# Kernel optimization log

Hardware: AMD Instinct MI355X
Metric: run time of the kernel (lower is better)

Reference implementation:

```python
"""One inference step of a 2-layer hybrid decoder trunk with parallel head groups (Hymba-style).

Every layer: x + W_out( concat[ GLA group , Retention group ] ) where both groups read the same
RMSNorm(x) through ONE combined input projection whose columns are partitioned into
  GLA:       q (4x64), k (4x64), v (4x128), silu gate (512), low-rank forget-gate input (16)
  Retention: q (4x64), k (4x64), v (4x128), silu gate (512)
GLA: S_t = diag(alpha_t) S_{t-1} + k_t^T v_t, o_t = q_t S_t, alpha_t = sigmoid(W2 W1 x_t + b)^(1/16).
Retention: S_t = gamma_h S_{t-1} + k_t^T v_t, o_t = q_t S_t, gamma_h = 1 - 2^(-5-h), rotary q/k.
Each branch output is normalised per head (RMSNorm for GLA, GroupNorm for retention), multiplied by
SiLU(gate), concatenated and sent through one output projection. Final RMSNorm at the end.

Inputs:
  x_prompt  (BATCH, SEQ, D_MODEL)           positions 0..SEQ-1, zero initial state
  x_sample  (DEC_BATCH, DEC_SEQ, D_MODEL)   positions PAST_LEN..PAST_LEN+DEC_SEQ-1
  state_gla (DEPTH, DEC_BATCH, GLA_HEADS, GLA_DK, GLA_DV)  GLA recurrent matrix state after PAST_LEN tokens
  state_ret (DEPTH, DEC_BATCH, RET_HEADS, RET_DK, RET_DV)  retention recurrent state after PAST_LEN tokens
  weights (stacked over DEPTH) and final norm gain.
Returns (y_prompt, y_sample, gla_state_prompt, ret_state_prompt, gla_state_sample, ret_state_sample):
  y_prompt          (BATCH, SEQ, D_MODEL)
  y_sample          (DEC_BATCH, DEC_SEQ, D_MODEL)
  gla_state_prompt  (DEPTH, BATCH, GLA_HEADS, GLA_DK, GLA_DV)
  ret_state_prompt  (DEPTH, BATCH, RET_HEADS, RET_DK, RET_DV)
  gla_state_sample  (DEPTH, DEC_BATCH, GLA_HEADS, GLA_DK, GLA_DV)
  ret_state_sample  (DEPTH, DEC_BATCH, RET_HEADS, RET_DK, RET_DV)
"""
import jax, jax.numpy as jnp
from jax import lax
import numpy as np

D_MODEL = 1024
BATCH = 8
SEQ = 2048
DEPTH = 2
DEC_BATCH = 128
DEC_SEQ = 1
PAST_LEN = 16384

MIX_WIDTH = D_MODEL
GLA_WIDTH = MIX_WIDTH // 2
RET_WIDTH = MIX_WIDTH - GLA_WIDTH
GLA_HEADS = 4
GLA_DV = GLA_WIDTH // GLA_HEADS
GLA_DK = GLA_DV // 2
GLA_RANK = 16
GLA_GATE_TAU = 16.0
RET_HEADS = 4
RET_DV = RET_WIDTH // RET_HEADS
RET_DK = RET_DV // 2
IN_COLS = (2 * GLA_HEADS * GLA_DK + 2 * GLA_WIDTH + GLA_RANK
           + 2 * RET_HEADS * RET_DK + 2 * RET_WIDTH)
CHUNK = 64
ROPE_BASE = 10000.0
EPS = 1e-6
GN_EPS = 1e-5


F32 = jnp.float32


def _rmsnorm(x, w):
    xf = x.astype(F32)
    y = xf * lax.rsqrt(jnp.mean(xf * xf, axis=-1, keepdims=True) + EPS) * w.astype(F32)
    return y.astype(x.dtype)


def _split_cols(z):
    sizes = (GLA_HEADS * GLA_DK, GLA_HEADS * GLA_DK, GLA_WIDTH, GLA_WIDTH, GLA_RANK,
             RET_HEADS * RET_DK, RET_HEADS * RET_DK, RET_WIDTH, RET_WIDTH)
    offs = np.cumsum(sizes)[:-1].tolist()
    return jnp.split(z, offs, axis=-1)


def _rope(x, pos):
    half = x.shape[-1] // 2
    inv = ROPE_BASE ** (-jnp.arange(half, dtype=F32) / half)
    ang = pos.astype(F32)[:, None] * inv[None, :]
    cos = jnp.cos(ang)[:, None, :]
    sin = jnp.sin(ang)[:, None, :]
    x1, x2 = x[..., :half], x[..., half:]
    return jnp.concatenate([x1 * cos - x2 * sin, x1 * sin + x2 * cos], axis=-1)


def _ret_log_gamma():
    return jnp.log(1.0 - jnp.power(2.0, -5.0 - jnp.arange(RET_HEADS, dtype=F32)))


def _to_chunks(a):
    b, t, h, d = a.shape
    return a.reshape(b, t // CHUNK, CHUNK, h, d).transpose(1, 0, 3, 2, 4)


def _from_chunks(o):
    n, b, h, c, d = o.shape
    return o.transpose(1, 0, 3, 2, 4).reshape(b, n * c, h, d)


def _gla_chunked(q, k, v, la, s0):
    mask = jnp.tril(jnp.ones((CHUNK, CHUNK), dtype=bool))

    def step(s, xs):
        qc, kc, vc, lc = xs
        b = jnp.cumsum(lc, axis=2)
        qd = qc * jnp.exp(b)
        kd = kc * jnp.exp(-b)
        att = jnp.where(mask, jnp.einsum('bhtk,bhsk->bhts', qd, kd), 0.0)
        o = jnp.einsum('bhts,bhsv->bhtv', att, vc) + jnp.einsum('bhtk,bhkv->bhtv', qd, s)
        b_last = b[:, :, -1:, :]
        s_new = (jnp.exp(b_last[:, :, 0, :])[..., None] * s
                 + jnp.einsum('bhsk,bhsv->bhkv', kc * jnp.exp(b_last - b), vc))
        return s_new, o

    s, o = lax.scan(step, s0, (_to_chunks(q), _to_chunks(k), _to_chunks(v), _to_chunks(la)))
    return _from_chunks(o), s


def _gla_recurrent(q, k, v, la, s0):
    def step(s, xs):
        qt, kt, vt, lt = xs
        s = jnp.exp(lt)[..., None] * s + kt[..., None] * vt[..., None, :]
        return s, jnp.einsum('bhk,bhkv->bhv', qt, s)

    s, o = lax.scan(step, s0, (q.swapaxes(0, 1), k.swapaxes(0, 1), v.swapaxes(0, 1), la.swapaxes(0, 1)))
    return o.swapaxes(0, 1), s


def _ret_chunked(q, k, v, s0):
    lg = _ret_log_gamma()
    idx = jnp.arange(CHUNK, dtype=F32)
    rel = idx[:, None] - idx[None, :]
    dmat = jnp.where(rel >= 0, jnp.exp(lg[:, None, None] * jnp.maximum(rel, 0.0)), 0.0)
    q_dec = jnp.exp(lg[:, None] * (idx + 1.0)[None, :])[None, :, :, None]
    k_dec = jnp.exp(lg[:, None] * (CHUNK - 1.0 - idx)[None, :])[None, :, :, None]
    chunk_dec = jnp.exp(lg * CHUNK)[None, :, None, None]

    def step(s, xs):
        qc, kc, vc = xs
        att = jnp.einsum('bhtk,bhsk->bhts', qc, kc) * dmat[None]
        o = jnp.einsum('bhts,bhsv->bhtv', att, vc) + jnp.einsum('bhtk,bhkv->bhtv', qc * q_dec, s)
        s_new = chunk_dec * s + jnp.einsum('bhsk,bhsv->bhkv', kc * k_dec, vc)
        return s_new, o

    s, o = lax.scan(step, s0, (_to_chunks(q), _to_chunks(k), _to_chunks(v)))
    return _from_chunks(o), s


def _ret_recurrent(q, k, v, s0):
    gamma = jnp.exp(_ret_log_gamma())[None, :, None, None]

    def step(s, xs):
        qt, kt, vt = xs
        s = gamma * s + kt[..., None] * vt[..., None, :]
        return s, jnp.einsum('bhk,bhkv->bhv', qt, s)

    s, o = lax.scan(step, s0, (q.swapaxes(0, 1), k.swapaxes(0, 1), v.swapaxes(0, 1)))
    return o.swapaxes(0, 1), s


def _layer(x, pos, s_gla, s_ret, norm_w, w_in, gla_w2, gla_b, gla_norm_w,
           ret_norm_w, ret_norm_b, w_out, chunked):
    B, T, _ = x.shape
    h = _rmsnorm(x, norm_w)
    z = jnp.einsum('btd,dc->btc', h, w_in).astype(F32)
    gq, gk, gv, gg, glr, rq, rk, rv, rg = _split_cols(z)
    q_a = gq.reshape(B, T, GLA_HEADS, GLA_DK) * (GLA_DK ** -0.5)
    k_a = gk.reshape(B, T, GLA_HEADS, GLA_DK)
    v_a = gv.reshape(B, T, GLA_HEADS, GLA_DV)
    la = (jax.nn.log_sigmoid(glr @ gla_w2.astype(F32) + gla_b.astype(F32)) / GLA_GATE_TAU
          ).reshape(B, T, GLA_HEADS, GLA_DK)
    q_b = _rope(rq.reshape(B, T, RET_HEADS, RET_DK), pos)
    k_b = _rope(rk.reshape(B, T, RET_HEADS, RET_DK), pos) * (RET_DK ** -0.5)
    v_b = rv.reshape(B, T, RET_HEADS, RET_DV)
    if chunked:
        o_a, s_gla_new = _gla_chunked(q_a, k_a, v_a, la, s_gla)
        o_b, s_ret_new = _ret_chunked(q_b, k_b, v_b, s_ret)
    else:
        o_a, s_gla_new = _gla_recurrent(q_a, k_a, v_a, la, s_gla)
        o_b, s_ret_new = _ret_recurrent(q_b, k_b, v_b, s_ret)
    o_a = o_a * lax.rsqrt(jnp.mean(o_a * o_a, axis=-1, keepdims=True) + EPS) * gla_norm_w.astype(F32)
    o_a = o_a.reshape(B, T, GLA_WIDTH) * jax.nn.silu(gg)
    mu = jnp.mean(o_b, axis=-1, keepdims=True)
    var = jnp.mean(jnp.square(o_b - mu), axis=-1, keepdims=True)
    o_b = ((o_b - mu) * lax.rsqrt(var + GN_EPS)).reshape(B, T, RET_WIDTH)
    o_b = (o_b * ret_norm_w.astype(F32) + ret_norm_b.astype(F32)) * jax.nn.silu(rg)
    mixed = jnp.concatenate([o_a, o_b], axis=-1).astype(x.dtype)
    y = x + jnp.einsum('btc,cd->btd', mixed, w_out)
    return y, s_gla_new, s_ret_new


def setup_inputs(seed: int = 0) -> dict:
    key = jax.random.key(seed)
    ks = jax.random.split(key, 14)
    nrm = jax.random.normal
    return {
        'x_prompt': nrm(ks[0], (BATCH, SEQ, D_MODEL), F32),
        'x_sample': nrm(ks[1], (DEC_BATCH, DEC_SEQ, D_MODEL), F32),
        'state_gla': nrm(ks[2], (DEPTH, DEC_BATCH, GLA_HEADS, GLA_DK, GLA_DV), F32),
        'state_ret': nrm(ks[3], (DEPTH, DEC_BATCH, RET_HEADS, RET_DK, RET_DV), F32),
        'norm_w': 1.0 + 0.05 * nrm(ks[4], (DEPTH, D_MODEL), F32),
        'w_in': nrm(ks[5], (DEPTH, D_MODEL, IN_COLS), F32) * D_MODEL ** -0.5,
        'gla_w2': nrm(ks[6], (DEPTH, GLA_RANK, GLA_HEADS * GLA_DK), F32) * GLA_RANK ** -0.5,
        'gla_b': 0.1 * nrm(ks[7], (DEPTH, GLA_HEADS * GLA_DK), F32),
        'gla_norm_w': 1.0 + 0.05 * nrm(ks[8], (DEPTH, GLA_DV), F32),
        'ret_norm_w': 1.0 + 0.05 * nrm(ks[9], (DEPTH, RET_WIDTH), F32),
        'ret_norm_b': 0.02 * nrm(ks[10], (DEPTH, RET_WIDTH), F32),
        'w_out': nrm(ks[11], (DEPTH, MIX_WIDTH, D_MODEL), F32) * MIX_WIDTH ** -0.5,
        'final_norm_w': 1.0 + 0.05 * nrm(ks[12], (D_MODEL,), F32),
    }


def reference(x_prompt, x_sample, state_gla, state_ret, norm_w, w_in, gla_w2, gla_b,
              gla_norm_w, ret_norm_w, ret_norm_b, w_out, final_norm_w):
    bp, tp, _ = x_prompt.shape
    bs, ts, _ = x_sample.shape
    pos_p = jnp.arange(tp, dtype=jnp.int32)
    pos_s = PAST_LEN + jnp.arange(ts, dtype=jnp.int32)
    hp, hs = x_prompt, x_sample
    gla_p, ret_p, gla_s, ret_s = [], [], [], []
    for l in range(DEPTH):
        w = (norm_w[l], w_in[l], gla_w2[l], gla_b[l], gla_norm_w[l], ret_norm_w[l], ret_norm_b[l], w_out[l])
        z_gla = jnp.zeros((bp, GLA_HEADS, GLA_DK, GLA_DV), F32)
        z_ret = jnp.zeros((bp, RET_HEADS, RET_DK, RET_DV), F32)
        hp, sg, sr = _layer(hp, pos_p, z_gla, z_ret, *w, chunked=True)
        gla_p.append(sg)
        ret_p.append(sr)
        hs, sg, sr = _layer(hs, pos_s, state_gla[l].astype(F32), state_ret[l].astype(F32), *w, chunked=False)
        gla_s.append(sg)
        ret_s.append(sr)
    y_prompt = _rmsnorm(hp, final_norm_w)
    y_sample = _rmsnorm(hs, final_norm_w)
    gla_state_prompt = jnp.stack(gla_p).astype(state_gla.dtype)
    ret_state_prompt = jnp.stack(ret_p).astype(state_ret.dtype)
    gla_state_sample = jnp.stack(gla_s).astype(state_gla.dtype)
    ret_state_sample = jnp.stack(ret_s).astype(state_ret.dtype)
    return (y_prompt, y_sample, gla_state_prompt, ret_state_prompt, gla_state_sample, ret_state_sample)
```

## Files before the change

kernel.hip:

```cpp
#include <hip/hip_runtime.h>
#include <cstdio>
#include <cstdint>

#ifndef P2_FAST
#define P2_FAST 1
#endif
#ifndef MK_ONE_LAUNCH
#define MK_ONE_LAUNCH 1
#endif

namespace pg8 {
#define PG8_LAS __attribute__((address_space(3)))
typedef unsigned short bf16_t;
typedef short bf16x8 __attribute__((ext_vector_type(8)));
typedef float f32x4 __attribute__((ext_vector_type(4)));
typedef unsigned u32x4 __attribute__((ext_vector_type(4)));
constexpr int BM = 256, BK = 64, HALF = 128, HTB = HALF * BK * 2, STAGE_BYTES = 8 * HTB, NXCD = 8, WGM = 8;

__host__ __device__ __forceinline__ int lds_byte(int r, int c) { const int st = (r >> 4) * 2 + (c >> 5), rr = r & 15, cc = c & 31, ob = rr * 64 + cc * 2; return st * 1024 + (ob ^ (((ob >> 9) & 1) << 5)); }
__host__ __device__ __forceinline__ void stage_rc(int b, int& R, int& C) { const int st = b / 1024, sb = b % 1024, swz = sb ^ (((sb >> 9) & 1) << 5); R = (st >> 1) * 16 + swz / 64; C = (st & 1) * 32 + (swz % 64) / 2; }
__host__ __device__ __forceinline__ int perm32(int rho) { const int n = rho >> 4, i = rho & 15; return 8 * (i >> 2) + 4 * n + (i & 3); }

struct Unit { int pm, pn; };
struct Gemm { const bf16_t* A; const bf16_t* Bt; int M, N, K; };

struct StaticOrder {
    int nM, nN, nwg, G, c;
    __host__ __device__ void init(int M, int N, int G_, int c_) { nM = M / BM; nN = N / BM; nwg = nM * nN; G = G_; c = c_; }
    __host__ __device__ bool next(int i, Unit& u) const {
        const long L = (long)i * G + c; if (L >= nwg) return false;
        int wgid = (int)L; { const int q = nwg / NXCD, r = nwg % NXCD, xcd = wgid % NXCD, off = wgid / NXCD; wgid = (xcd < r ? xcd * (q + 1) : r * (q + 1) + (xcd - r) * q) + off; }
        const int nig = WGM * nN, gid = wgid / nig, fm = gid * WGM, gsz = (nM - fm) < WGM ? (nM - fm) : WGM;
        u.pm = fm + ((wgid % nig) % gsz); u.pn = (wgid % nig) / gsz; return true;
    }
    __device__ __forceinline__ void a_ready(const Unit&) const {}
    __device__ __forceinline__ void done(const Unit&) const {}
};

__device__ __forceinline__ unsigned cvt_pk_bf16(float lo, float hi) { unsigned r; asm volatile("v_cvt_pk_bf16_f32 %0, %1, %2" : "=v"(r) : "v"(lo), "v"(hi)); return r; }

struct EpiBf16 {
    static constexpr bool PERM = true, AFTER_DRAIN = false;
    bf16_t* O; int ldc;
    __device__ __forceinline__ void operator()(const f32x4 (&acc)[2][2][4][2], const Unit& u, int wr, int wc, int fr, int fq) const {
        const int row0 = u.pm * BM + wr * 64 + fr; const int col0 = u.pn * BM + wc * 32 + 8 * fq;
#pragma unroll
        for (int ai = 0; ai < 2; ++ai)
#pragma unroll
            for (int m = 0; m < 4; ++m) { bf16_t* rowp = O + (size_t)(row0 + ai * HALF + m * 16) * ldc + col0;
#pragma unroll
                for (int bj = 0; bj < 2; ++bj) { const f32x4 v0 = acc[ai][bj][m][0], v1 = acc[ai][bj][m][1];
                    u32x4 w; w.x = cvt_pk_bf16(v0[0], v0[1]); w.y = cvt_pk_bf16(v0[2], v0[3]); w.z = cvt_pk_bf16(v1[0], v1[1]); w.w = cvt_pk_bf16(v1[2], v1[3]);
                    *(u32x4*)(rowp + bj * HALF) = w; } }
    }
};
struct EpiResid {
// ... 364 lines not shown
        __syncthreads();
        if (tid < nb) { float s = 0.f, s2 = 0.f;
            for (int d = 0; d < 128; ++d) { const float o = ob[tid * 128 + ((d + tid) & 127)]; s += o; s2 += o * o; }
            if (gla) { st[tid * 2] = 0.f; st[tid * 2 + 1] = 1.f / sqrtf(s2 * (1.f / 128.f) + EPS); }
            else { const float mu = s * (1.f / 128.f); float var = 0.f;
                for (int d = 0; d < 128; ++d) { const float o = ob[tid * 128 + ((d + tid) & 127)] - mu; var += o * o; }
                st[tid * 2] = mu; st[tid * 2 + 1] = 1.f / sqrtf(var * (1.f / 128.f) + GN_EPS); } }
        __syncthreads();
        for (int e = tid; e < nb * 128; e += 512) { const int t = e >> 7, d = e & 127;
            const float o = (ob[e] - st[t * 2]) * st[t * 2 + 1];
            const float g = bf2f(Z[(size_t)(row0 + t0 + t) * NINP + cg + d]);
            float y;
            if (gla) y = o * a.gla_norm_w[l * 128 + d] * silu(g);
            else y = (o * a.ret_norm_w[l * 512 + hh * 128 + d] + a.ret_norm_b[l * 512 + hh * 128 + d]) * silu(g);
            MIX[(size_t)(row0 + t0 + t) * D + hd * 128 + d] = (bf16)f2bf(y); }
        __syncthreads();
    }
    if (tid < 128) {
#pragma unroll
        for (int f = 0; f < 64; ++f) s_out[f * 128 + tid] = S[f];
    }
    __syncthreads();
}
__device__ __forceinline__ void p2_simple(const Frame& F, const Args& a, int l) {
    const int NIT = BATCH * 8 + DEC * 8;
    for (int it = F.vcu; it < NIT; it += F.G) {
        int row0, ntok, posrow, hd; const float* si; float* so;
        if (it < BATCH * 8) { const int b = it >> 3; hd = it & 7; const bool gla = hd < 4; const int hh = hd & 3;
            so = a.out + (gla ? O_GP : O_RP) + ((size_t)(l * BATCH + b) * 4 + hh) * 8192; si = nullptr; row0 = b * SEQ; ntok = SEQ; posrow = 0;
        } else { const int j = it - BATCH * 8, n = j >> 3; hd = j & 7; const bool gla = hd < 4; const int hh = hd & 3;
            si = (gla ? a.state_gla : a.state_ret) + ((size_t)(l * DEC + n) * 4 + hh) * 8192;
            so = a.out + (gla ? O_GS : O_RS) + ((size_t)(l * DEC + n) * 4 + hh) * 8192; row0 = MP + n; ntok = 1; posrow = SEQ;
        }
        p2_item(F, a, l, row0, ntok, posrow, hd, si, so);
    }
}


namespace p2 {
typedef short bf16x8 __attribute__((ext_vector_type(8)));
typedef float f32x16 __attribute__((ext_vector_type(16)));
typedef unsigned u32x4 __attribute__((ext_vector_type(4)));
typedef unsigned u32x2 __attribute__((ext_vector_type(2)));
typedef __bf16 bf16x2_t __attribute__((ext_vector_type(2)));
typedef float f32x2_t __attribute__((ext_vector_type(2)));
#define DI __device__ __forceinline__
#define MFMA32(a, b, c) __builtin_amdgcn_mfma_f32_32x32x16_bf16(__builtin_bit_cast(bf16x8, (a)), __builtin_bit_cast(bf16x8, (b)), (c), 0, 0, 0)
constexpr float LOG2E = 1.4426950408889634f;
constexpr int P2_SBUF = 0;
constexpr int P2_PW = 32768, P2_PWSZ = 15360;
constexpr int P2_QD = 0, P2_AT = 8192, P2_DS = 14336, P2_BL = 14592;
constexpr int P2_LBS = P2_PW + 8 * P2_PWSZ;
constexpr int P2_FLAG = P2_LBS + 256;
constexpr int P2_DEC = P2_FLAG + 256;

DI unsigned pk(float a, float b) { f32x2_t v = {a, b}; bf16x2_t r = __builtin_convertvector(v, bf16x2_t); return __builtin_bit_cast(unsigned, r); }
DI u32x4 pack8(const f32x16& x, int s) { u32x4 p; p.x = pk(x[8 * s], x[8 * s + 1]); p.y = pk(x[8 * s + 2], x[8 * s + 3]); p.z = pk(x[8 * s + 4], x[8 * s + 5]); p.w = pk(x[8 * s + 6], x[8 * s + 7]); return p; }
DI int crow(int reg, int h) { return (reg & 3) + 8 * (reg >> 2) + 4 * h; }
DI float lo16(unsigned w) { return __builtin_bit_cast(float, w << 16); }
DI float hi16(unsigned w) { return __builtin_bit_cast(float, w & 0xffff0000u); }
DI float fexp2(float x) { return __builtin_amdgcn_exp2f(x); }
DI float fast_silu(float g) { return g * __builtin_amdgcn_rcpf(1.0f + fexp2(-g * LOG2E)); }
DI float fast_logsig(float x) { const float e = fexp2(-fabsf(x) * LOG2E); return fminf(x, 0.f) - __builtin_amdgcn_logf(1.0f + e) * 0.69314718055994531f; }
DI f32x16 zero16() { f32x16 z;
#pragma unroll
    for (int i = 0; i < 16; ++i) z[i] = 0.f; return z; }
DI u32x4 frag_pred(bool p0, bool p1, bool p2_, bool p3, bool p4, bool p5, bool p6, bool p7) {
    u32x4 r; r.x = (p0 ? 0x3F80u : 0u) | (p1 ? 0x3F800000u : 0u); r.y = (p2_ ? 0x3F80u : 0u) | (p3 ? 0x3F800000u : 0u);
    r.z = (p4 ? 0x3F80u : 0u) | (p5 ? 0x3F800000u : 0u); r.w = (p6 ? 0x3F80u : 0u) | (p7 ? 0x3F800000u : 0u); return r; }
#define PERMK(s2, jj, h) (16 * (s2) + 8 * ((jj) >> 2) + 4 * (h) + ((jj) & 3))
#define NATK(s2, jj, h)  (16 * (s2) + 8 * (h) + (jj))
DI u32x4 frag_tri(int s2, int h, int fl)  { return frag_pred(PERMK(s2,0,h) <= fl, PERMK(s2,1,h) <= fl, PERMK(s2,2,h) <= fl, PERMK(s2,3,h) <= fl, PERMK(s2,4,h) <= fl, PERMK(s2,5,h) <= fl, PERMK(s2,6,h) <= fl, PERMK(s2,7,h) <= fl); }
DI u32x4 frag_iperm(int s2, int h, int fl) { return frag_pred(PERMK(s2,0,h) == fl, PERMK(s2,1,h) == fl, PERMK(s2,2,h) == fl, PERMK(s2,3,h) == fl, PERMK(s2,4,h) == fl, PERMK(s2,5,h) == fl, PERMK(s2,6,h) == fl, PERMK(s2,7,h) == fl); }
DI u32x4 frag_inat(int s2, int h, int fl)  { return frag_pred(NATK(s2,0,h) == fl, NATK(s2,1,h) == fl, NATK(s2,2,h) == fl, NATK(s2,3,h) == fl, NATK(s2,4,h) == fl, NATK(s2,5,h) == fl, NATK(s2,6,h) == fl, NATK(s2,7,h) == fl); }
DI void lds_fence() { asm volatile("s_waitcnt lgkmcnt(0)" ::: "memory"); }
DI void wait_flag(volatile LAS unsigned* p) { while (*p == 0u) __builtin_amdgcn_s_sleep(1); asm volatile("" ::: "memory"); }

DI void decode_items(const Frame& F, const Args& a, int l) {
    const int lane = F.lane, w = F.wave, pr = w >> 1, half = w & 1, hl = lane >> 5, l5 = lane & 31;
    const int item = F.vcu * 4 + pr, n = item >> 3, hd = item & 7, hh = hd & 3; const bool gla = hd < 4;
    const bf16* zr = (const bf16*)(a.ws + WS_Z) + (size_t)(MP + n) * NINP;
    const int cq = gla ? C_GQ + 64 * hh : C_RQ + 64 * hh, ck = gla ? C_GK + 64 * hh : C_RK + 64 * hh, cv = gla ? C_GV + 128 * hh : C_RV + 128 * hh, cg = gla ? C_GG + 128 * hh : C_RG + 128 * hh;
    float q, k, dec;
    if (gla) {
        float pre = a.gla_b[l * 256 + hh * 64 + lane];
#pragma unroll
        for (int r = 0; r < 16; ++r) pre += bf2f(zr[C_LR + r]) * a.gla_w2[(size_t)l * 4096 + r * 256 + hh * 64 + lane];
        dec = expf(log_sigmoid(pre) * (1.f / 16.f)); q = bf2f(zr[cq + lane]); k = bf2f(zr[ck + lane]);
    } else {
        const float* rp = (const float*)(a.ws + WS_ROPE) + (size_t)SEQ * 64; const int i = lane & 31;
        const float c = rp[i], s = rp[32 + i];
        const float q1 = bf2f(zr[cq + i]), q2 = bf2f(zr[cq + 32 + i]), k1 = bf2f(zr[ck + i]), k2 = bf2f(zr[ck + 32 + i]);
        q = (lane < 32) ? q1 * c - q2 * s : q1 * s + q2 * c; k = (lane < 32) ? k1 * c - k2 * s : k1 * s + k2 * c; dec = 1.0f - exp2f(-5.0f - (float)hh);
    }
    const u32x2 vraw = *(const u32x2*)(zr + cv + 4 * l5);
    const f32x4 v4 = {lo16(vraw.x), hi16(vraw.x), lo16(vraw.y), hi16(vraw.y)};
    const size_t sbase = ((size_t)(l * DEC + n) * 4 + hh) * 8192;
    const float* sin_ = (gla ? a.state_gla : a.state_ret) + sbase; float* sout = a.out + (gla ? O_GS : O_RS) + sbase;
    f32x4 o4 = {0.f, 0.f, 0.f, 0.f};
    f32x4 Sv[16];
#pragma unroll
    for (int r = 0; r < 16; ++r) Sv[r] = *(const GAS f32x4*)(sin_ + (size_t)(32 * half + 2 * r + hl) * 128 + 4 * l5);
#pragma unroll
    for (int r = 0; r < 16; ++r) { const int f = 32 * half + 2 * r + hl;
        const float qf = __shfl(q, f), kf = __shfl(k, f), df = __shfl(dec, f);
        const f32x4 sn = Sv[r] * df + v4 * kf; *(GAS f32x4*)(sout + (size_t)f * 128 + 4 * l5) = sn; o4 += sn * qf; }
    o4.x += __shfl_xor(o4.x, 32); o4.y += __shfl_xor(o4.y, 32); o4.z += __shfl_xor(o4.z, 32); o4.w += __shfl_xor(o4.w, 32);
    LAS f32x4* px = (LAS f32x4*)(F.lds + P2_DEC + pr * 512);
    if (half == 1 && lane < 32) px[l5] = o4;
    __syncthreads();
    if (half == 0) {
        o4 += px[l5];
        float s1 = (o4.x + o4.y) + (o4.z + o4.w), s2 = (o4.x * o4.x + o4.y * o4.y) + (o4.z * o4.z + o4.w * o4.w);
#pragma unroll
        for (int m = 1; m < 32; m <<= 1) { s1 += __shfl_xor(s1, m); s2 += __shfl_xor(s2, m); }
        const u32x2 graw = *(const u32x2*)(zr + cg + 4 * l5);
        const f32x4 g4 = {lo16(graw.x), hi16(graw.x), lo16(graw.y), hi16(graw.y)};
        f32x4 y;
        if (gla) { const float rs = 1.f / sqrtf(s2 * (1.f / 128.f) + EPS); const f32x4 wn = *(const f32x4*)(a.gla_norm_w + l * 128 + 4 * l5); y = o4 * rs * wn; }
        else { const float mu = s1 * (1.f / 128.f); const f32x4 dlt = o4 - mu; float var = (dlt.x * dlt.x + dlt.y * dlt.y) + (dlt.z * dlt.z + dlt.w * dlt.w);
#pragma unroll
            for (int m = 1; m < 32; m <<= 1) var += __shfl_xor(var, m);
            const float rs = 1.f / sqrtf(var * (1.f / 128.f) + GN_EPS);
            const f32x4 wn = *(const f32x4*)(a.ret_norm_w + l * 512 + hh * 128 + 4 * l5), bn = *(const f32x4*)(a.ret_norm_b + l * 512 + hh * 128 + 4 * l5); y = dlt * rs * wn + bn; }
        y.x *= silu(g4.x); y.y *= silu(g4.y); y.z *= silu(g4.z); y.w *= silu(g4.w);
        if (lane < 32) { u32x2 o; o.x = pk(y.x, y.y); o.y = pk(y.z, y.w); *(u32x2*)((bf16*)(a.ws + WS_MIX) + (size_t)(MP + n) * D + hd * 128 + 4 * l5) = o; }
    }
}

DI void p2_fast(const Frame& F, const Args& a, const int l, const XcdBarrier& bar) {
    const int lane = F.lane, w = F.wave, fl = lane & 31, h = lane >> 5;
    const int seq = F.vcu >> 2, jr = F.vcu & 3, b = seq >> 3, hd = seq & 7, hh = hd & 3; const bool gla = hd < 4;
    const int c = 8 * jr + w, row0 = b * SEQ + 64 * c;
    const int cq = gla ? C_GQ + 64 * hh : C_RQ + 64 * hh, ck = gla ? C_GK + 64 * hh : C_RK + 64 * hh, cv = gla ? C_GV + 128 * hh : C_RV + 128 * hh, cg = gla ? C_GG + 128 * hh : C_RG + 128 * hh;
    const bf16* Z = (const bf16*)(a.ws + WS_Z);
    LAS unsigned char* pw = F.lds + P2_PW + w * P2_PWSZ;
    LAS f32x4* sbuf = (LAS f32x4*)(F.lds + P2_SBUF);
    volatile LAS unsigned* flg = (volatile LAS unsigned*)(F.lds + P2_FLAG);
    LAS float* lbs = (LAS float*)(F.lds + P2_LBS);
    float* ucomp = (float*)(a.ws + WS_COMP) + (size_t)(seq * 4) * 8256;
    if (F.tid < 64) flg[F.tid] = 0u;
    __syncthreads();
    decode_items(F, a, l);

    f32x16 bT[2][2];
    const float lg = __builtin_amdgcn_logf(1.0f - fexp2(-5.0f - (float)hh)) * 0.69314718055994531f;
    if (gla) {
        u32x4 w2h[2], w2l[2]; float bias[2];
#pragma unroll
        for (int fb = 0; fb < 2; ++fb) { const float* wp = a.gla_w2 + (size_t)l * 4096 + (8 * h) * 256 + hh * 64 + 32 * fb + fl; float v[8];
#pragma unroll
            for (int jj = 0; jj < 8; ++jj) v[jj] = wp[jj * 256];
#pragma unroll
            for (int d = 0; d < 4; ++d) { const unsigned hi = pk(v[2 * d], v[2 * d + 1]); w2h[fb][d] = hi; w2l[fb][d] = pk(v[2 * d] - lo16(hi), v[2 * d + 1] - hi16(hi)); }
            bias[fb] = a.gla_b[l * 256 + hh * 64 + 32 * fb + fl]; }
        u32x4 ga[2];
#pragma unroll
        for (int tb = 0; tb < 2; ++tb) ga[tb] = *(const u32x4*)(Z + (size_t)(row0 + 32 * tb + fl) * NINP + C_LR + 8 * h);
        u32x4 Xh[2][2][2], Xl[2][2][2];
#pragma unroll
        for (int tb = 0; tb < 2; ++tb)
#pragma unroll
            for (int fb = 0; fb < 2; ++fb) { f32x16 acc;
#pragma unroll
                for (int i = 0; i < 16; ++i) acc[i] = bias[fb];
                acc = MFMA32(ga[tb], w2h[fb], acc); acc = MFMA32(ga[tb], w2l[fb], acc);
#pragma unroll
                for (int i = 0; i < 16; ++i) acc[i] = fast_logsig(acc[i]) * (1.f / 16.f);
#pragma unroll
                for (int s2 = 0; s2 < 2; ++s2)
#pragma unroll
                    for (int d = 0; d < 4; ++d) { const float a0 = acc[8 * s2 + 2 * d], a1 = acc[8 * s2 + 2 * d + 1]; const unsigned hi = pk(a0, a1);
                        Xh[tb][fb][s2][d] = hi; Xl[tb][fb][s2][d] = pk(a0 - lo16(hi), a1 - hi16(hi)); } }
        const u32x4 ones = {0x3F803F80u, 0x3F803F80u, 0x3F803F80u, 0x3F803F80u};
        const u32x4 tri0 = frag_tri(0, h, fl), tri1 = frag_tri(1, h, fl);
#pragma unroll
        for (int fb = 0; fb < 2; ++fb)
#pragma unroll
            for (int tb = 0; tb < 2; ++tb) { f32x16 acc = zero16();
#pragma unroll
                for (int tp = 0; tp <= tb; ++tp)
#pragma unroll
                    for (int s2 = 0; s2 < 2; ++s2) { const u32x4 uf = (tp < tb) ? ones : (s2 == 0 ? tri0 : tri1);
                        acc = MFMA32(Xh[tp][fb][s2], uf, acc); acc = MFMA32(Xl[tp][fb][s2], uf, acc); }
                bT[fb][tb] = acc; }
    } else {
#pragma unroll
        for (int fb = 0; fb < 2; ++fb)
#pragma unroll
            for (int tb = 0; tb < 2; ++tb)
#pragma unroll
                for (int i = 0; i < 16; ++i) bT[fb][tb][i] = (float)(32 * tb + fl + 1) * lg;
    }
    {
// ... 37 lines not shown
        }
#pragma unroll
        for (int ks = 0; ks < 4; ++ks)
#pragma unroll
            for (int d = 0; d < 4; ++d) { const int fb = ks >> 1, s2 = ks & 1;
                const float e0 = bT[fb][tb][8 * s2 + 2 * d] * LOG2E, e1 = bT[fb][tb][8 * s2 + 2 * d + 1] * LOG2E;
                const unsigned uq = qd[tb][ks][d], uk = kd[tb][ks][d];
                qd[tb][ks][d] = pk(lo16(uq) * fexp2(e0), hi16(uq) * fexp2(e1)); kd[tb][ks][d] = pk(lo16(uk) * fexp2(-e0), hi16(uk) * fexp2(-e1)); }
    }
    {
        LAS u32x4* qpark = (LAS u32x4*)(pw + P2_QD); LAS u32x4* apark = (LAS u32x4*)(pw + P2_AT);
#pragma unroll
        for (int tb = 0; tb < 2; ++tb)
#pragma unroll
            for (int ks = 0; ks < 4; ++ks) qpark[(tb * 4 + ks) * 64 + lane] = qd[tb][ks];
#pragma unroll
        for (int tb = 0; tb < 2; ++tb)
#pragma unroll
            for (int sb = 0; sb <= tb; ++sb) { f32x16 acc = zero16();
#pragma unroll
                for (int ks = 0; ks < 4; ++ks) acc = MFMA32(kd[sb][ks], qd[tb][ks], acc);
                if (sb == tb) {
#pragma unroll
                    for (int i = 0; i < 16; ++i) acc[i] = (crow(i, h) <= fl) ? acc[i] : 0.f; }
                const int idx = (tb == 0) ? 0 : (sb == 0 ? 2 : 4);
                apark[(idx + 0) * 64 + lane] = pack8(acc, 0); apark[(idx + 1) * 64 + lane] = pack8(acc, 1); }
    }
    u32x4 kdT[2][2][2];
    {
        const u32x4 ip0 = frag_iperm(0, h, fl), ip1 = frag_iperm(1, h, fl);
#pragma unroll
        for (int sb = 0; sb < 2; ++sb)
#pragma unroll
            for (int fb = 0; fb < 2; ++fb) { f32x16 zt = zero16(); zt = MFMA32(kd[sb][2 * fb], ip0, zt); zt = MFMA32(kd[sb][2 * fb + 1], ip1, zt);
                kdT[fb][sb][0] = pack8(zt, 0); kdT[fb][sb][1] = pack8(zt, 1); }
    }
    f32x16 U[2][4];
    const u32x4 in0 = frag_inat(0, h, fl), in1 = frag_inat(1, h, fl);
#pragma unroll
    for (int db = 0; db < 4; ++db) {
        U[0][db] = zero16(); U[1][db] = zero16();
#pragma unroll
        for (int sb = 0; sb < 2; ++sb) {
            const bf16* zr = Z + (size_t)(row0 + 32 * sb + fl) * NINP + cv + 32 * db + 8 * h;
            const u32x4 va0 = *(const u32x4*)(zr), va1 = *(const u32x4*)(zr + 16);
            f32x16 zt = zero16(); zt = MFMA32(va0, in0, zt); zt = MFMA32(va1, in1, zt);
            const u32x4 vt0 = pack8(zt, 0), vt1 = pack8(zt, 1);
#pragma unroll
            for (int fb = 0; fb < 2; ++fb) { U[fb][db] = MFMA32(kdT[fb][sb][0], vt0, U[fb][db]); U[fb][db] = MFMA32(kdT[fb][sb][1], vt1, U[fb][db]); }
        }
    }
    {
        lds_fence();
        if (w > 0) wait_flag(flg + w);
        const LAS f32x4* dsw = (const LAS f32x4*)(pw + P2_DS);
        float* uc = ucomp + (size_t)jr * 8256;
#pragma unroll
        for (int fb = 0; fb < 2; ++fb)
#pragma unroll
            for (int db = 0; db < 4; ++db)
#pragma unroll
                for (int q4 = 0; q4 < 4; ++q4) { const int si = ((fb * 4 + db) * 4 + q4) * 64 + lane;
                    f32x4 s4 = {0.f, 0.f, 0.f, 0.f}; if (w > 0) s4 = sbuf[si];
                    const f32x4 d4 = dsw[(fb * 2 + h) * 4 + q4];
                    const f32x4 u4 = {U[fb][db][4 * q4], U[fb][db][4 * q4 + 1], U[fb][db][4 * q4 + 2], U[fb][db][4 * q4 + 3]};
                    const f32x4 n4 = d4 * (s4 + u4);
                    if (w < 7) sbuf[si] = n4; else *(GAS f32x4*)(uc + (size_t)si * 4) = n4; }
        if (lane < 32) { const LAS float* blw = (const LAS float*)(pw + P2_BL); float v = blw[lane], v2 = blw[32 + lane];
            if (w > 0) { v += lbs[lane]; v2 += lbs[32 + lane]; }
            if (w < 7) { lbs[lane] = v; lbs[32 + lane] = v2; } else { uc[8192 + lane] = fexp2(v * LOG2E); uc[8192 + 32 + lane] = fexp2(v2 * LOG2E); } }
        lds_fence();
        if (w < 7) flg[w + 1] = 1u;
    }
    xcd_barrier(bar);
    {
        const int fb = w >> 2;
#pragma unroll
        for (int q4 = 0; q4 < 4; ++q4) { const int si = (w * 4 + q4) * 64 + lane; f32x4 s4 = {0.f, 0.f, 0.f, 0.f};
            for (int i = 0; i < jr; ++i) { const float* uc = ucomp + (size_t)i * 8256; const f32x4 d4 = *(const GAS f32x4*)(uc + 8192 + (fb * 2 + h) * 16 + 4 * q4); const f32x4 u4 = *(const GAS f32x4*)(uc + (size_t)si * 4); s4 = d4 * s4 + u4; }
            sbuf[si] = s4; }
    }
    __syncthreads();
    u32x4 Sp[2][4][2];
    {
        if (w > 0) wait_flag(flg + 16 + w);
        const LAS f32x4* dsw = (const LAS f32x4*)(pw + P2_DS);
        float* so = a.out + (gla ? O_GP : O_RP) + ((size_t)(l * BATCH + b) * 4 + hh) * 8192;
#pragma unroll
        for (int fb = 0; fb < 2; ++fb)
#pragma unroll
            for (int db = 0; db < 4; ++db) { f32x16 st;
#pragma unroll
                for (int q4 = 0; q4 < 4; ++q4) { const int si = ((fb * 4 + db) * 4 + q4) * 64 + lane;
                    const f32x4 s4 = sbuf[si]; const f32x4 d4 = dsw[(fb * 2 + h) * 4 + q4];
                    const f32x4 u4 = {U[fb][db][4 * q4], U[fb][db][4 * q4 + 1], U[fb][db][4 * q4 + 2], U[fb][db][4 * q4 + 3]};
                    const f32x4 n4 = d4 * (s4 + u4);
                    st[4 * q4] = s4.x; st[4 * q4 + 1] = s4.y; st[4 * q4 + 2] = s4.z; st[4 * q4 + 3] = s4.w;
                    if (w < 7) sbuf[si] = n4;
                    else if (jr == 3) { float* sp = so + (size_t)(32 * fb + 8 * q4 + 4 * h) * 128 + 32 * db + fl; sp[0] = n4.x; sp[128] = n4.y; sp[256] = n4.z; sp[384] = n4.w; } }
                Sp[fb][db][0] = pack8(st, 0); Sp[fb][db][1] = pack8(st, 1); }
        lds_fence();
        if (w < 7) flg[16 + w + 1] = 1u;
    }
    bf16* MIX = (bf16*)(a.ws + WS_MIX);
#pragma unroll
    for (int tb = 0; tb < 2; ++tb) {
        const LAS u32x4* qpark = (const LAS u32x4*)(pw + P2_QD); const LAS u32x4* apark = (const LAS u32x4*)(pw + P2_AT);
        u32x4 qf[4];
#pragma unroll
        for (int ks = 0; ks < 4; ++ks) qf[ks] = qpark[(tb * 4 + ks) * 64 + lane];
        u32x4 af[2][2];
#pragma unroll
        for (int sb = 0; sb <= tb; ++sb) { const int idx = (tb == 0) ? 0 : (sb == 0 ? 2 : 4); af[sb][0] = apark[idx * 64 + lane]; af[sb][1] = apark[(idx + 1) * 64 + lane]; }
        f32x16 oT[4];
#pragma unroll
        for (int db = 0; db < 4; ++db) {
            f32x16 acc = zero16();
#pragma unroll
            for (int sb = 0; sb <= tb; ++sb) {
                const bf16* zr = Z + (size_t)(row0 + 32 * sb + fl) * NINP + cv + 32 * db + 8 * h;
                const u32x4 va0 = *(const u32x4*)(zr), va1 = *(const u32x4*)(zr + 16);
                f32x16 zt = zero16(); zt = MFMA32(va0, in0, zt); zt = MFMA32(va1, in1, zt);
                acc = MFMA32(pack8(zt, 0), af[sb][0], acc); acc = MFMA32(pack8(zt, 1), af[sb][1], acc);
            }
#pragma unroll
            for (int fb = 0; fb < 2; ++fb) { acc = MFMA32(Sp[fb][db][0], qf[2 * fb], acc); acc = MFMA32(Sp[fb][db][1], qf[2 * fb + 1], acc); }
            oT[db] = acc;
        }
        float s1 = 0.f, s2 = 0.f;
#pragma unroll
        for (int db = 0; db < 4; ++db)
#pragma unroll
            for (int i = 0; i < 16; ++i) { s1 += oT[db][i]; s2 += oT[db][i] * oT[db][i]; }
        s1 += __shfl_xor(s1, 32); s2 += __shfl_xor(s2, 32);
        float mu = 0.f, rs;
        if (gla) rs = 1.f / sqrtf(s2 * (1.f / 128.f) + EPS);
        else { mu = s1 * (1.f / 128.f); float var = 0.f;
#pragma unroll
            for (int db = 0; db < 4; ++db)
#pragma unroll
                for (int i = 0; i < 16; ++i) { const float dlt = oT[db][i] - mu; var += dlt * dlt; }
            var += __shfl_xor(var, 32); rs = 1.f / sqrtf(var * (1.f / 128.f) + GN_EPS); }
        const size_t rowg = (size_t)(row0 + 32 * tb + fl);
#pragma unroll
        for (int db = 0; db < 4; ++db)
#pragma unroll
            for (int q4 = 0; q4 < 4; ++q4) { const int dv = 32 * db + 8 * q4 + 4 * h;
                const u32x2 graw = *(const u32x2*)(Z + rowg * NINP + cg + dv);
                const float g0 = lo16(graw.x), g1 = hi16(graw.x), g2 = lo16(graw.y), g3 = hi16(graw.y);
                float y0, y1, y2, y3;
                if (gla) { const f32x4 wn = *(const f32x4*)(a.gla_norm_w + l * 128 + dv);
                    y0 = oT[db][4 * q4] * rs * wn.x; y1 = oT[db][4 * q4 + 1] * rs * wn.y; y2 = oT[db][4 * q4 + 2] * rs * wn.z; y3 = oT[db][4 * q4 + 3] * rs * wn.w; }
                else { const f32x4 wn = *(const f32x4*)(a.ret_norm_w + l * 512 + hh * 128 + dv), bn = *(const f32x4*)(a.ret_norm_b + l * 512 + hh * 128 + dv);
                    y0 = (oT[db][4 * q4] - mu) * rs * wn.x + bn.x; y1 = (oT[db][4 * q4 + 1] - mu) * rs * wn.y + bn.y; y2 = (oT[db][4 * q4 + 2] - mu) * rs * wn.z + bn.z; y3 = (oT[db][4 * q4 + 3] - mu) * rs * wn.w + bn.w; }
                u32x2 o; o.x = pk(y0 * fast_silu(g0), y1 * fast_silu(g1)); o.y = pk(y2 * fast_silu(g2), y3 * fast_silu(g3));
                *(u32x2*)(MIX + rowg * D + hd * 128 + dv) = o; }
    }
}
#undef DI
}


#define IN(k) (lo <= (k) && (k) < hi)
#define SEAM(k) do { if (IN(k) && IN((k) + 1)) xcd_barrier(bar); } while (0)
template <int l>
__device__ __forceinline__ void layer_body(const Frame& F, const Args& args, const XcdBarrier& bar, const int lo, const int hi) {
        constexpr int pb = 1 + 4 * l;
        if (IN(pb)) {
            pg8::Gemm g{(const bf16*)(args.ws + WS_H), (const bf16*)(args.ws + WS_WIN) + (size_t)l * NINP * D, MPAD, NINP, D};
            pg8::StaticOrder S; S.init(MPAD, NINP, F.G, (int)blockIdx.x);
            pg8::EpiBf16 E{(bf16*)(args.ws + WS_Z), NINP};
            pg8::gemm_phase<pg8::EpiBf16, pg8::StaticOrder>(F.lds + RING_OFF, g, S, E);
            SEAM(pb);
        }
        if (IN(pb + 1)) {
#if P2_FAST
            p2::p2_fast(F, args, l, bar);
#else
            p2_simple(F, args, l);
#endif
            SEAM(pb + 1); }
        if (IN(pb + 2)) {
            pg8::Gemm g{(const bf16*)(args.ws + WS_MIX), (const bf16*)(args.ws + WS_WOUT) + (size_t)l * D * D, MPAD, D, D};
            pg8::StaticOrder S; S.init(MPAD, D, F.G, (int)blockIdx.x);
            pg8::EpiResid E{l == 0 ? args.x_prompt : args.out + O_Y, args.out + O_Y, l == 0 ? args.x_sample : (const float*)(args.ws + WS_XS), (float*)(args.ws + WS_XS), D, MP};
            pg8::gemm_phase<pg8::EpiResid, pg8::StaticOrder>(F.lds + RING_OFF, g, S, E);
            SEAM(pb + 2);
        }
        if (IN(pb + 3)) { p4_norm(F, args, l); SEAM(pb + 3); }
}
#undef IN
#undef SEAM

constexpr int N_PHASES = 9;
__global__ void __launch_bounds__(NWAVES * 64, 2) hymba_fwd(Args args) {
    extern __shared__ __attribute__((aligned(16))) unsigned char lds[];
    Frame F;
    F.lds = (LAS unsigned char*)lds;
    F.tid = threadIdx.x; F.lane = F.tid & 63; F.wave = __builtin_amdgcn_readfirstlane(F.tid >> 6);
    F.G = gridDim.x; { const int bx = blockIdx.x; F.vcu = (F.G % 8 == 0) ? (bx % 8) * (F.G / 8) + bx / 8 : bx; }
    volatile LAS unsigned* MISC = (volatile LAS unsigned*)(F.lds + MISC_OFF);
    if (F.tid < 64) MISC[F.tid] = 0u;
    __syncthreads();
    unsigned* ctl = (unsigned*)(args.ws + WS_CTL);
    XcdBarrier bar; bar.bar = ctl + CW_BAR; bar.x = 0; bar.st = nullptr;
    const int lo = args.ph_lo, hi = args.ph_hi;
    const bool multi = (hi - lo) > 1;
    if (multi) bar = xcd_barrier_post(ctl + CW_BAR, MISC + 8);
#define IN(k) (lo <= (k) && (k) < hi)
#define SEAM(k) do { if (IN(k) && IN((k) + 1)) xcd_barrier(bar); } while (0)

    if (IN(0)) { p0_prologue(F, args); SEAM(0); }
    layer_body<0>(F, args, bar, lo, hi);
    layer_body<1>(F, args, bar, lo, hi);
#undef IN
#undef SEAM
}

extern "C" void kernel_launch(void* const* d_in, const int* in_sizes, int n_in, void* d_out, int out_size, void* d_ws, size_t ws_size, hipStream_t stream) {
    static int grid = 0;
    if (grid == 0) {
        int dev = 0, cus = 0, per_cu = 0;
        if (n_in != 13 || ws_size < WS_END) { fprintf(stderr, "kernel_launch: unexpected n_in %d / ws %zu\n", n_in, ws_size); grid = -1; return; }
        if (hipGetDevice(&dev) != hipSuccess || hipDeviceGetAttribute(&cus, hipDeviceAttributeMultiprocessorCount, dev) != hipSuccess) { grid = -1; return; }
        if (hipFuncSetAttribute((const void*)hymba_fwd, hipFuncAttributeMaxDynamicSharedMemorySize, LDS_BYTES) != hipSuccess) { fprintf(stderr, "kernel_launch: hipFuncSetAttribute failed\n"); grid = -1; return; }
        if (hipOccupancyMaxActiveBlocksPerMultiprocessor(&per_cu, (const void*)hymba_fwd, NWAVES * 64, LDS_BYTES) != hipSuccess || per_cu < 1) { fprintf(stderr, "kernel_launch: occupancy query says %d\n", per_cu); per_cu = 1; }
        (void)hipGetLastError();
        grid = cus * 1;
    }
    if (grid < 0) return;
    (void)hipMemsetAsync((char*)d_ws + WS_CTL, 0, CTL_ZERO_BYTES, stream);
    Args a{};
    a.x_prompt = (const float*)d_in[0]; a.x_sample = (const float*)d_in[1]; a.state_gla = (const float*)d_in[2]; a.state_ret = (const float*)d_in[3];
    a.norm_w = (const float*)d_in[4]; a.w_in = (const float*)d_in[5]; a.gla_w2 = (const float*)d_in[6]; a.gla_b = (const float*)d_in[7];
    a.gla_norm_w = (const float*)d_in[8]; a.ret_norm_w = (const float*)d_in[9]; a.ret_norm_b = (const float*)d_in[10]; a.w_out = (const float*)d_in[11];
    a.final_norm_w = (const float*)d_in[12];
    a.out = (float*)d_out; a.ws = (unsigned char*)d_ws;
#if MK_ONE_LAUNCH
    a.ph_lo = 0; a.ph_hi = N_PHASES;
    hipLaunchKernelGGL(hymba_fwd, dim3(grid), dim3(NWAVES * 64), LDS_BYTES, stream, a);
#else
    for (int p = 0; p < N_PHASES; ++p) { a.ph_lo = p; a.ph_hi = p + 1; hipLaunchKernelGGL(hymba_fwd, dim3(grid), dim3(NWAVES * 64), LDS_BYTES, stream, a); }
#endif
}
```

Baseline: 758.9 us.

## Pipeline inter-wave state scan per tile and cache norm weights in LDS

The cross-wave prefix scan over chunk states now uses a separate flag for each of the eight state tiles, so a wave can start on a tile as soon as its predecessor publishes it rather than after the whole state. The LDS scan buffer is zeroed up front so wave 0 can follow the same path. Norm weights and bias are staged once in LDS, and the gate loads and MIX stores are widened to 16 bytes using permlane32 swaps. A DUP_PHASE macro is added for timing experiments but is off by default; the change costs extra flag traffic and LDS space.

```diff
diff --git a/kernel.hip b/kernel.hip
--- a/kernel.hip
+++ b/kernel.hip
@@ -2,6 +2,9 @@
 #include <cstdio>
 #include <cstdint>
 
+#ifndef DUP_PHASE
+#define DUP_PHASE -1
+#endif
 #ifndef P2_FAST
 #define P2_FAST 1
 #endif
@@ -472,7 +475,8 @@
 constexpr int P2_QD = 0, P2_AT = 8192, P2_DS = 14336, P2_BL = 14592;
 constexpr int P2_LBS = P2_PW + 8 * P2_PWSZ;
 constexpr int P2_FLAG = P2_LBS + 256;
-constexpr int P2_DEC = P2_FLAG + 256;
+constexpr int P2_DEC = P2_FLAG + 512;
+constexpr int P2_WT = P2_DEC + 2048;
 
 DI unsigned pk(float a, float b) { f32x2_t v = {a, b}; bf16x2_t r = __builtin_convertvector(v, bf16x2_t); return __builtin_bit_cast(unsigned, r); }
 DI u32x4 pack8(const f32x16& x, int s) { u32x4 p; p.x = pk(x[8 * s], x[8 * s + 1]); p.y = pk(x[8 * s + 2], x[8 * s + 3]); p.z = pk(x[8 * s + 4], x[8 * s + 5]); p.w = pk(x[8 * s + 6], x[8 * s + 7]); return p; }
@@ -559,7 +563,12 @@
     volatile LAS unsigned* flg = (volatile LAS unsigned*)(F.lds + P2_FLAG);
     LAS float* lbs = (LAS float*)(F.lds + P2_LBS);
     float* ucomp = (float*)(a.ws + WS_COMP) + (size_t)(seq * 4) * 8256;
-    if (F.tid < 64) flg[F.tid] = 0u;
+    if (F.tid < 128) flg[F.tid] = 0u;
+#pragma unroll
+    for (int i = 0; i < 4; ++i) sbuf[F.tid + 512 * i] = (f32x4){0.f, 0.f, 0.f, 0.f};
+    { LAS float* wt = (LAS float*)(F.lds + P2_WT);
+      if (F.tid < 128) wt[F.tid] = gla ? a.gla_norm_w[l * 128 + F.tid] : a.ret_norm_w[l * 512 + hh * 128 + F.tid];
+      else if (F.tid < 256) wt[F.tid] = gla ? 0.f : a.ret_norm_b[l * 512 + hh * 128 + F.tid - 128]; }
     __syncthreads();
     decode_items(F, a, l);
 
@@ -703,25 +712,30 @@
     }
     {
         lds_fence();
-        if (w > 0) wait_flag(flg + w);
         const LAS f32x4* dsw = (const LAS f32x4*)(pw + P2_DS);
         float* uc = ucomp + (size_t)jr * 8256;
 #pragma unroll
         for (int fb = 0; fb < 2; ++fb)
 #pragma unroll
-            for (int db = 0; db < 4; ++db)
-#pragma unroll
-                for (int q4 = 0; q4 < 4; ++q4) { const int si = ((fb * 4 + db) * 4 + q4) * 64 + lane;
-                    f32x4 s4 = {0.f, 0.f, 0.f, 0.f}; if (w > 0) s4 = sbuf[si];
-                    const f32x4 d4 = dsw[(fb * 2 + h) * 4 + q4];
+            for (int db = 0; db < 4; ++db) { const int T = fb * 4 + db;
+                if (w > 0) wait_flag(flg + w * 8 + T);
+                f32x4 n4[4];
+#pragma unroll
+                for (int q4 = 0; q4 < 4; ++q4) { const f32x4 s4 = sbuf[(T * 4 + q4) * 64 + lane]; const f32x4 d4 = dsw[(fb * 2 + h) * 4 + q4];
                     const f32x4 u4 = {U[fb][db][4 * q4], U[fb][db][4 * q4 + 1], U[fb][db][4 * q4 + 2], U[fb][db][4 * q4 + 3]};
-                    const f32x4 n4 = d4 * (s4 + u4);
-                    if (w < 7) sbuf[si] = n4; else *(GAS f32x4*)(uc + (size_t)si * 4) = n4; }
-        if (lane < 32) { const LAS float* blw = (const LAS float*)(pw + P2_BL); float v = blw[lane], v2 = blw[32 + lane];
-            if (w > 0) { v += lbs[lane]; v2 += lbs[32 + lane]; }
-            if (w < 7) { lbs[lane] = v; lbs[32 + lane] = v2; } else { uc[8192 + lane] = fexp2(v * LOG2E); uc[8192 + 32 + lane] = fexp2(v2 * LOG2E); } }
-        lds_fence();
-        if (w < 7) flg[w + 1] = 1u;
+                    n4[q4] = d4 * (s4 + u4); }
+                if (T == 0 && lane < 32) {
+                    const LAS float* blw = (const LAS float*)(pw + P2_BL); float v = blw[lane], v2 = blw[32 + lane];
+                    if (w > 0) { v += lbs[lane]; v2 += lbs[32 + lane]; }
+                    if (w < 7) { lbs[lane] = v; lbs[32 + lane] = v2; } else { uc[8192 + lane] = fexp2(v * LOG2E); uc[8192 + 32 + lane] = fexp2(v2 * LOG2E); } }
+                if (w < 7) {
+#pragma unroll
+                    for (int q4 = 0; q4 < 4; ++q4) sbuf[(T * 4 + q4) * 64 + lane] = n4[q4];
+                    lds_fence(); flg[(w + 1) * 8 + T] = 1u;
+                } else {
+#pragma unroll
+                    for (int q4 = 0; q4 < 4; ++q4) *(GAS f32x4*)(uc + (size_t)((T * 4 + q4) * 64 + lane) * 4) = n4[q4];
+                } }
     }
     xcd_barrier(bar);
     {
@@ -734,28 +748,32 @@
     __syncthreads();
     u32x4 Sp[2][4][2];
     {
-        if (w > 0) wait_flag(flg + 16 + w);
         const LAS f32x4* dsw = (const LAS f32x4*)(pw + P2_DS);
         float* so = a.out + (gla ? O_GP : O_RP) + ((size_t)(l * BATCH + b) * 4 + hh) * 8192;
 #pragma unroll
         for (int fb = 0; fb < 2; ++fb)
 #pragma unroll
-            for (int db = 0; db < 4; ++db) { f32x16 st;
-#pragma unroll
-                for (int q4 = 0; q4 < 4; ++q4) { const int si = ((fb * 4 + db) * 4 + q4) * 64 + lane;
-                    const f32x4 s4 = sbuf[si]; const f32x4 d4 = dsw[(fb * 2 + h) * 4 + q4];
+            for (int db = 0; db < 4; ++db) { const int T = fb * 4 + db; f32x16 st; f32x4 n4[4];
+                if (w > 0) wait_flag(flg + 64 + w * 8 + T);
+#pragma unroll
+                for (int q4 = 0; q4 < 4; ++q4) { const f32x4 s4 = sbuf[(T * 4 + q4) * 64 + lane]; const f32x4 d4 = dsw[(fb * 2 + h) * 4 + q4];
                     const f32x4 u4 = {U[fb][db][4 * q4], U[fb][db][4 * q4 + 1], U[fb][db][4 * q4 + 2], U[fb][db][4 * q4 + 3]};
-                    const f32x4 n4 = d4 * (s4 + u4);
-                    st[4 * q4] = s4.x; st[4 * q4 + 1] = s4.y; st[4 * q4 + 2] = s4.z; st[4 * q4 + 3] = s4.w;
-                    if (w < 7) sbuf[si] = n4;
-                    else if (jr == 3) { float* sp = so + (size_t)(32 * fb + 8 * q4 + 4 * h) * 128 + 32 * db + fl; sp[0] = n4.x; sp[128] = n4.y; sp[256] = n4.z; sp[384] = n4.w; } }
+                    n4[q4] = d4 * (s4 + u4);
+                    st[4 * q4] = s4.x; st[4 * q4 + 1] = s4.y; st[4 * q4 + 2] = s4.z; st[4 * q4 + 3] = s4.w; }
+                if (w < 7) {
+#pragma unroll
+                    for (int q4 = 0; q4 < 4; ++q4) sbuf[(T * 4 + q4) * 64 + lane] = n4[q4];
+                    lds_fence(); flg[64 + (w + 1) * 8 + T] = 1u;
+                } else if (jr == 3) {
+#pragma unroll
+                    for (int q4 = 0; q4 < 4; ++q4) { float* sp = so + (size_t)(32 * fb + 8 * q4 + 4 * h) * 128 + 32 * db + fl; sp[0] = n4[q4].x; sp[128] = n4[q4].y; sp[256] = n4[q4].z; sp[384] = n4[q4].w; }
+                }
                 Sp[fb][db][0] = pack8(st, 0); Sp[fb][db][1] = pack8(st, 1); }
-        lds_fence();
-        if (w < 7) flg[16 + w + 1] = 1u;
     }
     bf16* MIX = (bf16*)(a.ws + WS_MIX);
 #pragma unroll
     for (int tb = 0; tb < 2; ++tb) {
+        int rowb = row0 + 32 * tb + fl; asm volatile("" : "+v"(rowb));
         const LAS u32x4* qpark = (const LAS u32x4*)(pw + P2_QD); const LAS u32x4* apark = (const LAS u32x4*)(pw + P2_AT);
         u32x4 qf[4];
 #pragma unroll
@@ -769,7 +787,7 @@
             f32x16 acc = zero16();
 #pragma unroll
             for (int sb = 0; sb <= tb; ++sb) {
-                const bf16* zr = Z + (size_t)(row0 + 32 * sb + fl) * NINP + cv + 32 * db + 8 * h;
+                const bf16* zr = Z + (size_t)(rowb + 32 * (sb - tb)) * NINP + cv + 32 * db + 8 * h;
                 const u32x4 va0 = *(const u32x4*)(zr), va1 = *(const u32x4*)(zr + 16);
                 f32x16 zt = zero16(); zt = MFMA32(va0, in0, zt); zt = MFMA32(va1, in1, zt);
                 acc = MFMA32(pack8(zt, 0), af[sb][0], acc); acc = MFMA32(pack8(zt, 1), af[sb][1], acc);
@@ -792,20 +810,30 @@
 #pragma unroll
                 for (int i = 0; i < 16; ++i) { const float dlt = oT[db][i] - mu; var += dlt * dlt; }
             var += __shfl_xor(var, 32); rs = 1.f / sqrtf(var * (1.f / 128.f) + GN_EPS); }
-        const size_t rowg = (size_t)(row0 + 32 * tb + fl);
-#pragma unroll
-        for (int db = 0; db < 4; ++db)
-#pragma unroll
-            for (int q4 = 0; q4 < 4; ++q4) { const int dv = 32 * db + 8 * q4 + 4 * h;
-                const u32x2 graw = *(const u32x2*)(Z + rowg * NINP + cg + dv);
-                const float g0 = lo16(graw.x), g1 = hi16(graw.x), g2 = lo16(graw.y), g3 = hi16(graw.y);
-                float y0, y1, y2, y3;
-                if (gla) { const f32x4 wn = *(const f32x4*)(a.gla_norm_w + l * 128 + dv);
-                    y0 = oT[db][4 * q4] * rs * wn.x; y1 = oT[db][4 * q4 + 1] * rs * wn.y; y2 = oT[db][4 * q4 + 2] * rs * wn.z; y3 = oT[db][4 * q4 + 3] * rs * wn.w; }
-                else { const f32x4 wn = *(const f32x4*)(a.ret_norm_w + l * 512 + hh * 128 + dv), bn = *(const f32x4*)(a.ret_norm_b + l * 512 + hh * 128 + dv);
-                    y0 = (oT[db][4 * q4] - mu) * rs * wn.x + bn.x; y1 = (oT[db][4 * q4 + 1] - mu) * rs * wn.y + bn.y; y2 = (oT[db][4 * q4 + 2] - mu) * rs * wn.z + bn.z; y3 = (oT[db][4 * q4 + 3] - mu) * rs * wn.w + bn.w; }
-                u32x2 o; o.x = pk(y0 * fast_silu(g0), y1 * fast_silu(g1)); o.y = pk(y2 * fast_silu(g2), y3 * fast_silu(g3));
-                *(u32x2*)(MIX + rowg * D + hd * 128 + dv) = o; }
+        const size_t rowg = (size_t)rowb;
+        const LAS float* wt = (const LAS float*)(F.lds + P2_WT);
+#pragma unroll
+        for (int db = 0; db < 4; ++db) {
+            u32x4 gq[2];
+#pragma unroll
+            for (int p = 0; p < 2; ++p) { gq[p] = *(const u32x4*)(Z + rowg * NINP + cg + 32 * db + 16 * p + 8 * h);
+                { auto r = __builtin_amdgcn_permlane32_swap(gq[p].x, gq[p].z, false, false); gq[p].x = r[0]; gq[p].z = r[1]; }
+                { auto r = __builtin_amdgcn_permlane32_swap(gq[p].y, gq[p].w, false, false); gq[p].y = r[0]; gq[p].w = r[1]; } }
+#pragma unroll
+            for (int p = 0; p < 2; ++p) { u32x4 ow;
+#pragma unroll
+                for (int e = 0; e < 2; ++e) { const int q4 = 2 * p + e, dv = 32 * db + 8 * q4 + 4 * h;
+                    const unsigned ga = e == 0 ? gq[p].x : gq[p].z, gb = e == 0 ? gq[p].y : gq[p].w;
+                    const float g0 = lo16(ga), g1 = hi16(ga), g2 = lo16(gb), g3 = hi16(gb);
+                    const f32x4 wn = *(const LAS f32x4*)(wt + dv);
+                    float y0 = (oT[db][4 * q4] - mu) * rs * wn.x, y1 = (oT[db][4 * q4 + 1] - mu) * rs * wn.y, y2 = (oT[db][4 * q4 + 2] - mu) * rs * wn.z, y3 = (oT[db][4 * q4 + 3] - mu) * rs * wn.w;
+                    if (!gla) { const f32x4 bn = *(const LAS f32x4*)(wt + 128 + dv); y0 += bn.x; y1 += bn.y; y2 += bn.z; y3 += bn.w; }
+                    const unsigned o0 = pk(y0 * fast_silu(g0), y1 * fast_silu(g1)), o1 = pk(y2 * fast_silu(g2), y3 * fast_silu(g3));
+                    if (e == 0) { ow.x = o0; ow.y = o1; } else { ow.z = o0; ow.w = o1; } }
+                { auto r = __builtin_amdgcn_permlane32_swap(ow.x, ow.z, false, false); ow.x = r[0]; ow.z = r[1]; }
+                { auto r = __builtin_amdgcn_permlane32_swap(ow.y, ow.w, false, false); ow.y = r[0]; ow.w = r[1]; }
+                *(u32x4*)(MIX + rowg * D + hd * 128 + 32 * db + 16 * p + 8 * h) = ow; }
+        }
     }
 }
 #undef DI
@@ -817,28 +845,30 @@
 template <int l>
 __device__ __forceinline__ void layer_body(const Frame& F, const Args& args, const XcdBarrier& bar, const int lo, const int hi) {
         constexpr int pb = 1 + 4 * l;
-        if (IN(pb)) {
+        if (IN(pb)) for (int rep = 0; rep < (DUP_PHASE == pb ? 2 : 1); ++rep) {
             pg8::Gemm g{(const bf16*)(args.ws + WS_H), (const bf16*)(args.ws + WS_WIN) + (size_t)l * NINP * D, MPAD, NINP, D};
             pg8::StaticOrder S; S.init(MPAD, NINP, F.G, (int)blockIdx.x);
             pg8::EpiBf16 E{(bf16*)(args.ws + WS_Z), NINP};
             pg8::gemm_phase<pg8::EpiBf16, pg8::StaticOrder>(F.lds + RING_OFF, g, S, E);
-            SEAM(pb);
+            if (rep == (DUP_PHASE == pb ? 1 : 0)) SEAM(pb);
         }
         if (IN(pb + 1)) {
 #if P2_FAST
-            p2::p2_fast(F, args, l, bar);
+            { const int nrep = (DUP_PHASE == pb + 1) ? 2 + args.ph_lo : 1;
+#pragma unroll 1
+              for (int rep = 0; rep < nrep; ++rep) { p2::p2_fast(F, args, l, bar); __syncthreads(); } }
 #else
             p2_simple(F, args, l);
 #endif
             SEAM(pb + 1); }
-        if (IN(pb + 2)) {
+        if (IN(pb + 2)) for (int rep = 0; rep < (DUP_PHASE == pb + 2 ? 2 : 1); ++rep) {
             pg8::Gemm g{(const bf16*)(args.ws + WS_MIX), (const bf16*)(args.ws + WS_WOUT) + (size_t)l * D * D, MPAD, D, D};
             pg8::StaticOrder S; S.init(MPAD, D, F.G, (int)blockIdx.x);
             pg8::EpiResid E{l == 0 ? args.x_prompt : args.out + O_Y, args.out + O_Y, l == 0 ? args.x_sample : (const float*)(args.ws + WS_XS), (float*)(args.ws + WS_XS), D, MP};
             pg8::gemm_phase<pg8::EpiResid, pg8::StaticOrder>(F.lds + RING_OFF, g, S, E);
-            SEAM(pb + 2);
-        }
-        if (IN(pb + 3)) { p4_norm(F, args, l); SEAM(pb + 3); }
+            if (rep == (DUP_PHASE == pb + 2 ? 1 : 0)) SEAM(pb + 2);
+        }
+        if (IN(pb + 3)) { if (DUP_PHASE == pb + 3) p4_norm(F, args, l); p4_norm(F, args, l); SEAM(pb + 3); }
 }
 #undef IN
 #undef SEAM
@@ -861,7 +891,7 @@
 #define IN(k) (lo <= (k) && (k) < hi)
 #define SEAM(k) do { if (IN(k) && IN((k) + 1)) xcd_barrier(bar); } while (0)
 
-    if (IN(0)) { p0_prologue(F, args); SEAM(0); }
+    if (IN(0)) { if (DUP_PHASE == 0) p0_prologue(F, args); p0_prologue(F, args); SEAM(0); }
     layer_body<0>(F, args, bar, lo, hi);
     layer_body<1>(F, args, bar, lo, hi);
 #undef IN
```

After: 688.4 us. -9.3%, faster.
